# Performance work log

Measured on AMD Instinct MI355X. Metric: run time of the kernel, lower is better.

Reference implementation:

```python
"""Hybrid decoder trunk: short gated convolution layers (A) followed by stick-breaking attention layers (B) that share one cross-layer K/V (YOCO-style). Every layer also cross-attends into 256 memory tokens.

Inputs:  x   (BATCH, SEQ, D_MODEL) float32 residual stream
         mem (BATCH, N_MEM, D_MODEL) float32 memory tokens
         per-layer parameters, stacked along a leading layer axis
Output:  (BATCH, SEQ, D_MODEL) final-RMSNorm'd residual stream
"""
import math
import jax, jax.numpy as jnp
from jax import lax

D_MODEL = 1024
BATCH = 4
SEQ = 4096
DEPTH = 4

N_MEM = 256
HEAD_DIM = 64
MIX_WIDTH = D_MODEL
MEM_HEADS = 4
MEM_WIDTH = MEM_HEADS * HEAD_DIM
MAIN_WIDTH = MIX_WIDTH - MEM_WIDTH
SB_HEADS = MAIN_WIDTH // HEAD_DIM
CONV_WIDTH = 3
D_FF = -(-8 * D_MODEL // (3 * 256)) * 256
N_A_LAYERS = DEPTH // 2
N_B_LAYERS = DEPTH - N_A_LAYERS
BLOCK_Q = 128
EPS = 1e-6


def rmsnorm(x, g):
    xf = x.astype(jnp.float32)
    y = xf * lax.rsqrt(jnp.mean(xf * xf, axis=-1, keepdims=True) + EPS)
    return (y * g.astype(jnp.float32)).astype(x.dtype)


def causal_short_conv(u, w):
    c = u.shape[-1]
    return lax.conv_general_dilated(
        u, w[:, None, :].astype(u.dtype), window_strides=(1,),
        padding=[(CONV_WIDTH - 1, 0)],
        dimension_numbers=("NWC", "WIO", "NWC"),
        feature_group_count=c)


def memory_cross_attention(q, mem_k, mem_v):
    scale = 1.0 / math.sqrt(HEAD_DIM)
    s = jnp.einsum("bshd,bmhd->bhsm", q.astype(jnp.float32), mem_k.astype(jnp.float32)) * scale
    p = jax.nn.softmax(s, axis=-1)
    o = jnp.einsum("bhsm,bmhd->bshd", p, mem_v.astype(jnp.float32))
    return o.astype(q.dtype)


def stick_breaking_attention(q, k, v):
    b, s_len, h, d = q.shape
    scale = 1.0 / math.sqrt(d)
    qh = jnp.transpose(q, (0, 2, 1, 3)).astype(jnp.float32)
    kh = jnp.transpose(k, (0, 2, 1, 3)).astype(jnp.float32)
    vh = jnp.transpose(v, (0, 2, 1, 3)).astype(jnp.float32)
    outs = []
    for blk in range(s_len // BLOCK_Q):
        start = blk * BLOCK_Q
        end = start + BLOCK_Q
        qb = qh[:, :, start:end]
        kb = kh[:, :, :end]
        vb = vh[:, :, :end]
        z = jnp.einsum("bhtd,bhsd->bhts", qb, kb) * scale
        t_idx = start + jnp.arange(BLOCK_Q)[:, None]
        s_idx = jnp.arange(end)[None, :]
        causal = s_idx < t_idx
        log_not = jnp.where(causal, jax.nn.log_sigmoid(-z), 0.0)
        tail = lax.cumsum(log_not, axis=3, reverse=True) - log_not
        log_a = jax.nn.log_sigmoid(z) + tail
        a = jnp.where(causal, jnp.exp(log_a), 0.0)
        outs.append(jnp.einsum("bhts,bhsd->bhtd", a, vb))
    o = jnp.concatenate(outs, axis=2)
    return jnp.transpose(o, (0, 2, 1, 3)).astype(q.dtype)


def swiglu(h, w_gate, w_up, w_down):
    return (jax.nn.silu(h @ w_gate) * (h @ w_up)) @ w_down


def setup_inputs(seed: int = 0) -> dict:
    key = jax.random.key(seed)
    ks = jax.random.split(key, 16)
    f32 = jnp.float32

    def nrm(k, shape, fan_in):
        return jax.random.normal(k, shape, f32) * (fan_in ** -0.5)

    def gain(k, shape):
        return jnp.ones(shape, f32) + 0.02 * jax.random.normal(k, shape, f32)

    x = jax.random.normal(ks[0], (BATCH, SEQ, D_MODEL), f32)
    mem = jax.random.normal(ks[1], (BATCH, N_MEM, D_MODEL), f32)
    return {
        "x": x,
        "mem": mem,
        "mix_norm": gain(ks[2], (DEPTH, D_MODEL)),
        "a_in": nrm(ks[3], (N_A_LAYERS, D_MODEL, 3 * MAIN_WIDTH + MEM_WIDTH), D_MODEL),
        "conv_w": nrm(ks[4], (N_A_LAYERS, CONV_WIDTH, MAIN_WIDTH), CONV_WIDTH),
        "b_in": nrm(ks[5], (N_B_LAYERS, D_MODEL, MAIN_WIDTH + MEM_WIDTH), D_MODEL),
        "kv_norm": gain(ks[6], (D_MODEL,)),
        "w_kv_shared": nrm(ks[7], (D_MODEL, 2 * MAIN_WIDTH), D_MODEL),
        "w_mem_kv": nrm(ks[8], (DEPTH, D_MODEL, 2 * MEM_WIDTH), D_MODEL),
        "w_o": nrm(ks[9], (DEPTH, MIX_WIDTH, D_MODEL), MIX_WIDTH),
        "ffn_norm": gain(ks[10], (DEPTH, D_MODEL)),
        "w_gate": nrm(ks[11], (DEPTH, D_MODEL, D_FF), D_MODEL),
        "w_up": nrm(ks[12], (DEPTH, D_MODEL, D_FF), D_MODEL),
        "w_down": nrm(ks[13], (DEPTH, D_FF, D_MODEL), D_FF),
        "mem_norm": gain(ks[14], (D_MODEL,)),
        "final_norm": gain(ks[15], (D_MODEL,)),
    }


def reference(x, mem, mix_norm, a_in, conv_w, b_in, kv_norm, w_kv_shared, w_mem_kv,
              w_o, ffn_norm, w_gate, w_up, w_down, mem_norm, final_norm):
    b, s_len, _ = x.shape
    m_len = mem.shape[1]
    mem_n = rmsnorm(mem, mem_norm)
    k_sh = None
    v_sh = None
    for i in range(DEPTH):
        h = rmsnorm(x, mix_norm[i])
        mkv = (mem_n @ w_mem_kv[i]).reshape(b, m_len, 2, MEM_HEADS, HEAD_DIM)
        mem_k, mem_v = mkv[:, :, 0], mkv[:, :, 1]
        if i < N_A_LAYERS:
            p = h @ a_in[i]
            b_gate = p[..., :MAIN_WIDTH]
            c_gate = p[..., MAIN_WIDTH:2 * MAIN_WIDTH]
            u = p[..., 2 * MAIN_WIDTH:3 * MAIN_WIDTH]
            q_mem = p[..., 3 * MAIN_WIDTH:]
            y_main = b_gate * causal_short_conv(c_gate * u, conv_w[i])
        else:
            j = i - N_A_LAYERS
            p = h @ b_in[j]
            q_sb = p[..., :MAIN_WIDTH].reshape(b, s_len, SB_HEADS, HEAD_DIM)
            q_mem = p[..., MAIN_WIDTH:]
            y_main = stick_breaking_attention(q_sb, k_sh, v_sh).reshape(b, s_len, MAIN_WIDTH)
        y_mem = memory_cross_attention(
            q_mem.reshape(b, s_len, MEM_HEADS, HEAD_DIM), mem_k, mem_v
        ).reshape(b, s_len, MEM_WIDTH)
        x = x + jnp.concatenate([y_main, y_mem], axis=-1) @ w_o[i]
        x = x + swiglu(rmsnorm(x, ffn_norm[i]), w_gate[i], w_up[i], w_down[i])
        if i == N_A_LAYERS - 1:
            kv = (rmsnorm(x, kv_norm) @ w_kv_shared).reshape(b, s_len, 2, SB_HEADS, HEAD_DIM)
            k_sh, v_sh = kv[:, :, 0], kv[:, :, 1]
    return rmsnorm(x, final_norm)
```

## Files before the change

### kernel.hip

```cpp
#include <hip/hip_runtime.h>
#include <hip/hip_cooperative_groups.h>
#include <cstdio>
#include <cstdint>
namespace cg = cooperative_groups;

#define LAS __attribute__((address_space(3)))
typedef unsigned short bf16_t;
typedef short bf16x8 __attribute__((ext_vector_type(8)));
typedef short s16x4 __attribute__((ext_vector_type(4)));
typedef float f32x4 __attribute__((ext_vector_type(4)));
typedef float f32x16 __attribute__((ext_vector_type(16)));
typedef unsigned u32x4 __attribute__((ext_vector_type(4)));
typedef unsigned u32x2 __attribute__((ext_vector_type(2)));

constexpr int SEQ = 4096, NB = 4, TT = NB * SEQ, DM = 1024, NMEM = 256, MROWS = NB * NMEM, FF = 2816, MAINW = 768, MEMW = 256, NHSB = 12, NHM = 4;
constexpr int PA = 2560;
constexpr int PB = 1024;
constexpr float EPS = 1e-6f, LOG2E = 1.4426950408889634f, LN2 = 0.6931471805599453f;

constexpr size_t MiB = 1u << 20;
constexpr size_t WS_CTL = 0, CTL_ZERO_BYTES = 65536;
constexpr size_t WS_SSQX = 1 * MiB;
constexpr size_t WS_SSQM = 2 * MiB;
constexpr size_t WS_MEMB = 3 * MiB;
constexpr size_t WS_MK = 5 * MiB;
constexpr size_t WS_MVT = 7 * MiB;
constexpr size_t WS_MKVW = 9 * MiB;
constexpr size_t WS_WSLOT = 13 * MiB, SLOT_BYTES = 24 * MiB;
constexpr size_t SL_WIN = 0, SL_WO = 5 * MiB, SL_WGU = 7 * MiB, SL_WD = 18 * MiB;
constexpr size_t WS_XB = 61 * MiB;
constexpr size_t WS_KSH = 93 * MiB;
constexpr size_t WS_VT = 117 * MiB;
constexpr size_t WS_PACT = 141 * MiB;
constexpr size_t WS_END = 229 * MiB;

constexpr int NWAVES = 8, LDS_BYTES = 147456;

namespace pg8 {
constexpr int BM = 256, BK = 64, HALF = 128, HTB = HALF * BK * 2, STAGE_BYTES = 8 * HTB, NXCD = 8, WGM = 8;
__host__ __device__ __forceinline__ int lds_byte(int r, int c) { const int st = (r >> 4) * 2 + (c >> 5), rr = r & 15, cc = c & 31, ob = rr * 64 + cc * 2; return st * 1024 + (ob ^ (((ob >> 9) & 1) << 5)); }
__host__ __device__ __forceinline__ void stage_rc(int b, int& R, int& C) { const int st = b / 1024, sb = b % 1024, swz = sb ^ (((sb >> 9) & 1) << 5); R = (st >> 1) * 16 + swz / 64; C = (st & 1) * 32 + (swz % 64) / 2; }
__host__ __device__ __forceinline__ int perm32(int rho) { const int n = rho >> 4, i = rho & 15; return 8 * (i >> 2) + 4 * n + (i & 3); }

struct Unit { int pm, pn; };
struct Gemm { const bf16_t* A; const bf16_t* Bt; int M, N, K, lda; };

struct StaticOrder {
    int nM, nN, nwg, G, c;
    __host__ __device__ void init(int M, int N, int G_, int c_) { nM = M / BM; nN = N / BM; nwg = nM * nN; G = G_; c = c_; }
    __host__ __device__ bool next(int i, Unit& u) const {
        const long L = (long)i * G + c; if (L >= nwg) return false;
        int wgid = (int)L; { const int q = nwg / NXCD, r = nwg % NXCD, xcd = wgid % NXCD, off = wgid / NXCD; wgid = (xcd < r ? xcd * (q + 1) : r * (q + 1) + (xcd - r) * q) + off; }
        const int nig = WGM * nN, gid = wgid / nig, fm = gid * WGM, gsz = (nM - fm) < WGM ? (nM - fm) : WGM;
        u.pm = fm + ((wgid % nig) % gsz); u.pn = (wgid % nig) / gsz; return true;
    }
};

__device__ __forceinline__ unsigned cvt_pk_bf16(float lo, float hi) { unsigned r; asm volatile("v_cvt_pk_bf16_f32 %0, %1, %2" : "=v"(r) : "v"(lo), "v"(hi)); return r; }

__device__ __forceinline__ float row_rs(const float* ssq, int row, int fq) {
    const f32x4 p = *(const f32x4*)(ssq + (size_t)row * 16 + 4 * fq);
    float s = (p[0] + p[1]) + (p[2] + p[3]);
    s += __shfl_xor(s, 16); s += __shfl_xor(s, 32);
    return __builtin_amdgcn_rsqf(s * (1.0f / 1024.0f) + EPS);
}
__device__ __forceinline__ void store_tile_normal(const f32x4 (&acc)[2][2][4][2], const float (&rs)[2][4], bf16_t* base, int ld, int row0, int col0) {
#pragma unroll
    for (int ai = 0; ai < 2; ++ai)
#pragma unroll
        for (int m = 0; m < 4; ++m) { bf16_t* rowp = base + (size_t)(row0 + ai * HALF + m * 16) * ld + col0; const float s = rs[ai][m];
#pragma unroll
            for (int bj = 0; bj < 2; ++bj) { const f32x4 v0 = acc[ai][bj][m][0] * s, v1 = acc[ai][bj][m][1] * s;
                u32x4 w; w.x = cvt_pk_bf16(v0[0], v0[1]); w.y = cvt_pk_bf16(v0[2], v0[3]); w.z = cvt_pk_bf16(v1[0], v1[1]); w.w = cvt_pk_bf16(v1[2], v1[3]);
                *(u32x4*)(rowp + bj * HALF) = w; } }
}
__device__ __forceinline__ void store_tile_trans(const f32x4 (&acc)[2][2][4][2], const float (&rs)[2][4], bf16_t* OT, int sh, int nct, int row0, int col0) {
#pragma unroll
    for (int ai = 0; ai < 2; ++ai)
#pragma unroll
        for (int m = 0; m < 4; ++m) { const int row = row0 + ai * HALF + m * 16; const float s = rs[ai][m];
            const size_t rb = (size_t)(row >> sh) * nct; const int rr = row & ((1 << sh) - 1);
#pragma unroll
            for (int bj = 0; bj < 2; ++bj)
#pragma unroll
                for (int n = 0; n < 2; ++n) { const f32x4 v = acc[ai][bj][m][n] * s; const unsigned w0 = cvt_pk_bf16(v[0], v[1]), w1 = cvt_pk_bf16(v[2], v[3]);
                    const int c = col0 + bj * HALF + 4 * n;
                    OT[((rb + c + 0) << sh) + rr] = (bf16_t)(w0 & 0xffffu); OT[((rb + c + 1) << sh) + rr] = (bf16_t)(w0 >> 16);
                    OT[((rb + c + 2) << sh) + rr] = (bf16_t)(w1 & 0xffffu); OT[((rb + c + 3) << sh) + rr] = (bf16_t)(w1 >> 16); } }
}
struct EpiProj {
    static constexpr bool PERM = true;
    const float* ssq; bf16_t* O0; int ld0, nt0; bf16_t* O1; int ld1, nt1; bf16_t* OT; int sh, nct;
    __device__ __forceinline__ void operator()(const f32x4 (&acc)[2][2][4][2], const Unit& u, int wr, int wc, int fr, int fq) const {
        const int row0 = u.pm * BM + wr * 64 + fr; float rs[2][4];
#pragma unroll
        for (int ai = 0; ai < 2; ++ai)
#pragma unroll
            for (int m = 0; m < 4; ++m) rs[ai][m] = row_rs(ssq, row0 + ai * HALF + m * 16, fq);
        const int cw = wc * 32 + 8 * fq;
        if (u.pn < nt0) store_tile_normal(acc, rs, O0, ld0, row0, u.pn * BM + cw);
        else if (u.pn < nt0 + nt1) store_tile_normal(acc, rs, O1, ld1, row0, (u.pn - nt0) * BM + cw);
        else store_tile_trans(acc, rs, OT, sh, nct, row0, (u.pn - nt0 - nt1) * BM + cw);
    }
};
struct EpiMKV {
    static constexpr bool PERM = true;
    const float* ssq; bf16_t* MK; bf16_t* MVT;
    __device__ __forceinline__ void operator()(const f32x4 (&acc)[2][2][4][2], const Unit& u, int wr, int wc, int fr, int fq) const {
        const int row0 = u.pm * BM + wr * 64 + fr; float rs[2][4];
#pragma unroll
        for (int ai = 0; ai < 2; ++ai)
#pragma unroll
            for (int m = 0; m < 4; ++m) rs[ai][m] = row_rs(ssq, row0 + ai * HALF + m * 16, fq);
        const int cw = wc * 32 + 8 * fq, l = u.pn >> 1;
        if ((u.pn & 1) == 0) store_tile_normal(acc, rs, MK + (size_t)l * MROWS * 256, 256, row0, cw);
        else store_tile_trans(acc, rs, MVT + (size_t)l * MROWS * 256, 8, 256, row0, cw);
    }
};
struct EpiSwiGLU {
    static constexpr bool PERM = true;
    const float* ssq; bf16_t* O; int ldc;
    __device__ __forceinline__ void operator()(const f32x4 (&acc)[2][2][4][2], const Unit& u, int wr, int wc, int fr, int fq) const {
        const int row0 = u.pm * BM + wr * 64 + fr, col0 = u.pn * HALF + wc * 32 + 8 * fq;
#pragma unroll
        for (int ai = 0; ai < 2; ++ai)
#pragma unroll
            for (int m = 0; m < 4; ++m) { const int row = row0 + ai * HALF + m * 16; const float s = row_rs(ssq, row, fq);
                float o[8];
#pragma unroll
                for (int n = 0; n < 2; ++n)
#pragma unroll
                    for (int i = 0; i < 4; ++i) { const float g = acc[ai][0][m][n][i] * s, up = acc[ai][1][m][n][i] * s;
                        o[4 * n + i] = g * __builtin_amdgcn_rcpf(1.0f + __builtin_amdgcn_exp2f(-g * LOG2E)) * up; }
                u32x4 w; w.x = cvt_pk_bf16(o[0], o[1]); w.y = cvt_pk_bf16(o[2], o[3]); w.z = cvt_pk_bf16(o[4], o[5]); w.w = cvt_pk_bf16(o[6], o[7]);
                *(u32x4*)(O + (size_t)row * ldc + col0) = w; }
    }
};
struct EpiRes {
    static constexpr bool PERM = true;
    const float* base; float* out; bf16_t* xb; float* ssq;
    __device__ __forceinline__ void operator()(const f32x4 (&acc)[2][2][4][2], const Unit& u, int wr, int wc, int fr, int fq) const {
        const int row0 = u.pm * BM + wr * 64 + fr, col0 = u.pn * BM + wc * 32 + 8 * fq;
#pragma unroll
        for (int ai = 0; ai < 2; ++ai)
#pragma unroll
            for (int m = 0; m < 4; ++m) { const int row = row0 + ai * HALF + m * 16; const size_t off = (size_t)row * DM + col0; float sq = 0.f;
#pragma unroll
                for (int bj = 0; bj < 2; ++bj) { const f32x4 b0 = *(const f32x4*)(base + off + bj * HALF), b1 = *(const f32x4*)(base + off + bj * HALF + 4);
                    const f32x4 x0 = b0 + acc[ai][bj][m][0], x1 = b1 + acc[ai][bj][m][1];
                    *(f32x4*)(out + off + bj * HALF) = x0; *(f32x4*)(out + off + bj * HALF + 4) = x1;
                    u32x4 w; w.x = cvt_pk_bf16(x0[0], x0[1]); w.y = cvt_pk_bf16(x0[2], x0[3]); w.z = cvt_pk_bf16(x1[0], x1[1]); w.w = cvt_pk_bf16(x1[2], x1[3]);
                    *(u32x4*)(xb + off + bj * HALF) = w;
                    sq += (x0[0] * x0[0] + x0[1] * x0[1]) + (x0[2] * x0[2] + x0[3] * x0[3]) + (x1[0] * x1[0] + x1[1] * x1[1]) + (x1[2] * x1[2] + x1[3] * x1[3]); }
                sq += __shfl_xor(sq, 16); sq += __shfl_xor(sq, 32);
                if (fq == 0) ssq[(size_t)row * 16 + u.pn * 4 + wc] = sq; }
    }
};

template <class Epi, class Sched, bool ALIGN_EPI>
__device__ __forceinline__ void gemm_phase(LAS unsigned char* lds, const Gemm g, const Sched& S, const Epi& E) {
    int tid = threadIdx.x; asm volatile("" : "+v"(tid));
    const int wid = __builtin_amdgcn_readfirstlane(tid >> 6), lane = tid & 63, wr = wid >> 2, wc = wid & 3, fr = lane & 15, fq = lane >> 4;
    const int K = g.K, nt = K / BK;
    unsigned voffA[2], voffB[2];
#pragma unroll
    for (int i = 0; i < 2; ++i) { int R, C; stage_rc(tid * 16 + i * 8192, R, C); const int Rb = Epi::PERM ? ((R & ~31) + perm32(R & 31)) : R;
        voffA[i] = (unsigned)(R * g.lda + C) * 2u; voffB[i] = (unsigned)(Rb * K + C) * 2u; }
    const size_t kstep = (size_t)(BK * 2);
    const size_t hstepA = (size_t)HALF * g.lda * 2, hstepB = (size_t)HALF * K * 2;
    const size_t tstepA = 2 * hstepA, tstepB = 2 * hstepB;
    const unsigned ldsw = (unsigned)wid * 1024u;
    const int aoff = lds_byte(wr * 64 + fr, fq * 8), boff = lds_byte(wc * 32 + fr, fq * 8);
#define PG8_SA(b, h) (((b) * 2 + (h)) * HTB)
#define PG8_SB(b, h) ((4 + (b) * 2 + (h)) * HTB)
#define PG8_STAGE(bufoff, gbase, voff) do { _Pragma("unroll") for (int _i = 0; _i < 2; ++_i) \
        __builtin_amdgcn_global_load_lds((const unsigned*)((const char*)(gbase) + (voff)[_i]), (LAS unsigned*)(lds + (bufoff) + ldsw + _i * 8192), 16, 0, 0); } while (0)
#define PG8_LDA(dst, b, h) do { _Pragma("unroll") for (int m = 0; m < 4; ++m) _Pragma("unroll") for (int k = 0; k < 2; ++k) dst[m][k] = *(const LAS bf16x8*)(lds + PG8_SA(b, h) + aoff + m * 2048 + k * 1024); } while (0)
#define PG8_LDB(dst, b, h) do { _Pragma("unroll") for (int n = 0; n < 2; ++n) _Pragma("unroll") for (int k = 0; k < 2; ++k) dst[n][k] = *(const LAS bf16x8*)(lds + PG8_SB(b, h) + boff + n * 2048 + k * 1024); } while (0)
#define PG8_MMA(ai, bj, At, Bt) do { __builtin_amdgcn_s_setprio(1); _Pragma("unroll") for (int m = 0; m < 4; ++m) _Pragma("unroll") for (int n = 0; n < 2; ++n) _Pragma("unroll") for (int k = 0; k < 2; ++k) \
        acc[ai][bj][m][n] = __builtin_amdgcn_mfma_f32_16x16x32_bf16(Bt[n][k], At[m][k], acc[ai][bj][m][n], 0, 0, 0); __builtin_amdgcn_s_setprio(0); } while (0)
#define PG8_WAIT_V(n) asm volatile("s_waitcnt vmcnt(" #n ")" ::: "memory")
#define PG8_WAIT_L(n) asm volatile("s_waitcnt lgkmcnt(" #n ")" ::: "memory")
#define PG8_BAR __builtin_amdgcn_s_barrier()
#define PG8_SCHED __builtin_amdgcn_sched_barrier(0)
    Unit cur, nxt; int ui = 0;
    if (!S.next(0, cur)) return;
    f32x4 acc[2][2][4][2];
#pragma unroll
    for (int a = 0; a < 2; ++a)
#pragma unroll
        for (int b = 0; b < 2; ++b)
#pragma unroll
            for (int m = 0; m < 4; ++m)
#pragma unroll
                for (int n = 0; n < 2; ++n) acc[a][b][m][n] = (f32x4){0.f, 0.f, 0.f, 0.f};
    bf16x8 At[4][2], B0[2][2], B1[2][2];
    const char* cA = (const char*)g.A + (size_t)cur.pm * tstepA; const char* cB = (const char*)g.Bt + (size_t)cur.pn * tstepB;
    PG8_STAGE(PG8_SB(0, 0), cB, voffB); PG8_STAGE(PG8_SB(0, 1), cB + hstepB, voffB); PG8_STAGE(PG8_SA(0, 0), cA, voffA); PG8_STAGE(PG8_SA(0, 1), cA + hstepA, voffA);
    if (wr == 1) PG8_BAR;
    PG8_WAIT_V(2); PG8_BAR;
    PG8_STAGE(PG8_SB(1, 0), cB + kstep, voffB); PG8_STAGE(PG8_SA(1, 0), cA + kstep, voffA); PG8_STAGE(PG8_SB(1, 1), cB + hstepB + kstep, voffB);
    PG8_WAIT_V(6); PG8_BAR;
    for (;;) {
        const bool has_next = S.next(ui + 1, nxt);
        const char* nA = has_next ? (const char*)g.A + (size_t)nxt.pm * tstepA : cA; const char* nB = has_next ? (const char*)g.Bt + (size_t)nxt.pn * tstepB : cB;
        for (int t = 0; t < nt; t += 2) {
            const bool last = (t == nt - 2);
            const char* a1 = cA + (size_t)(t + 1) * kstep;
            const char* a2 = last ? nA : cA + (size_t)(t + 2) * kstep; const char* b2 = last ? nB : cB + (size_t)(t + 2) * kstep;
            const char* a3 = a2 + kstep; const char* b3 = b2 + kstep;
            PG8_LDB(B0, 0, 0); PG8_LDB(B1, 0, 1); PG8_SCHED; PG8_LDA(At, 0, 0); PG8_STAGE(PG8_SA(1, 1), a1 + hstepA, voffA);
            PG8_WAIT_V(8); PG8_WAIT_L(0); PG8_BAR; PG8_MMA(0, 0, At, B0); PG8_MMA(0, 1, At, B1); PG8_BAR; PG8_SCHED;
            PG8_LDA(At, 0, 1); PG8_STAGE(PG8_SB(0, 0), b2, voffB); PG8_STAGE(PG8_SB(0, 1), b2 + hstepB, voffB); PG8_STAGE(PG8_SA(0, 0), a2, voffA);
            PG8_WAIT_V(8); PG8_WAIT_L(0); PG8_BAR; PG8_MMA(1, 0, At, B0); PG8_MMA(1, 1, At, B1); PG8_BAR; PG8_SCHED;
            PG8_LDB(B0, 1, 0); PG8_LDB(B1, 1, 1); PG8_SCHED; PG8_LDA(At, 1, 0); PG8_STAGE(PG8_SA(0, 1), a2 + hstepA, voffA);
            PG8_WAIT_V(8); PG8_WAIT_L(0); PG8_BAR; PG8_MMA(0, 0, At, B0); PG8_MMA(0, 1, At, B1); PG8_BAR; PG8_SCHED;
            PG8_LDA(At, 1, 1); PG8_STAGE(PG8_SB(1, 0), b3, voffB); PG8_STAGE(PG8_SB(1, 1), b3 + hstepB, voffB); PG8_STAGE(PG8_SA(1, 0), a3, voffA);
            PG8_WAIT_V(8); PG8_WAIT_L(0); PG8_BAR; PG8_MMA(1, 0, At, B0); PG8_MMA(1, 1, At, B1); PG8_BAR; PG8_SCHED;
        }
        if constexpr (ALIGN_EPI) { if (wr == 0) PG8_BAR; }
        E(acc, cur, wr, wc, fr, fq);
        if (!has_next) break;
#pragma unroll
        for (int a = 0; a < 2; ++a)
#pragma unroll
            for (int b = 0; b < 2; ++b)
#pragma unroll
                for (int m = 0; m < 4; ++m)
#pragma unroll
                    for (int n = 0; n < 2; ++n) acc[a][b][m][n] = (f32x4){0.f, 0.f, 0.f, 0.f};
        cur = nxt; cA = nA; cB = nB; ++ui;
        if constexpr (ALIGN_EPI) { if (wr == 1) PG8_BAR; }
    }
    PG8_WAIT_V(0);
    if constexpr (!ALIGN_EPI) { if (wr == 0) PG8_BAR; }
    PG8_BAR;
#undef PG8_SA
#undef PG8_SB
#undef PG8_STAGE
#undef PG8_LDA
#undef PG8_LDB
#undef PG8_MMA
#undef PG8_WAIT_V
#undef PG8_WAIT_L
#undef PG8_BAR
#undef PG8_SCHED
}
}

__device__ __forceinline__ float wave_sum(float v) {
#pragma unroll
    for (int o = 1; o < 64; o <<= 1) v += __shfl_xor(v, o);
    return v;
}
__device__ __forceinline__ unsigned pk2(float lo, float hi) { return pg8::cvt_pk_bf16(lo, hi); }
__device__ __forceinline__ float bf_lo(unsigned w) { return __uint_as_float(w << 16); }
__device__ __forceinline__ float bf_hi(unsigned w) { return __uint_as_float(w & 0xffff0000u); }
__device__ __forceinline__ int crow(int r, int hi) { return (r & 3) + 8 * (r >> 2) + 4 * hi; }

__device__ __forceinline__ void tr_item(const float* W, int N, int k0, int n0, const float* gain, float scale, bf16_t* WT, int Kd, int drow0, LAS float* scr, int lane) {
#pragma unroll 8
    for (int i = 0; i < 32; ++i) { const int kk = 2 * i + (lane >> 5); const float g = gain ? gain[k0 + kk] * scale : scale;
        scr[kk * 33 + (lane & 31)] = W[(size_t)(k0 + kk) * N + n0 + (lane & 31)] * g; }
    asm volatile("s_waitcnt lgkmcnt(0)" ::: "memory");
    const int c = lane & 7;
#pragma unroll
    for (int j = 0; j < 4; ++j) { const int n = (lane >> 3) + 8 * j; const LAS float* s = scr + (8 * c) * 33 + n;
        u32x4 o; o.x = pk2(s[0 * 33], s[1 * 33]); o.y = pk2(s[2 * 33], s[3 * 33]); o.z = pk2(s[4 * 33], s[5 * 33]); o.w = pk2(s[6 * 33], s[7 * 33]);
        *(u32x4*)(WT + (size_t)(drow0 + n) * Kd + k0 + 8 * c) = o; }
    asm volatile("s_waitcnt lgkmcnt(0)" ::: "memory");
}
enum { MAP_ID = 0, MAP_AIN = 1, MAP_GATE = 2, MAP_UP = 3 };
__device__ __forceinline__ void conv_job(int& base, const float* W, int K, int N, const float* gain, float scale, bf16_t* WT, int Kd, int map, int row_off, LAS float* scr, int gw, int ngw, int lane) {
    const int nblk = N / 32, nitems = (K / 64) * nblk;
    int first = (gw - (base % ngw)); if (first < 0) first += ngw;
    for (int it = first; it < nitems; it += ngw) {
        const int kb = it / nblk, nb = it % nblk, n0 = 32 * nb; int drow0 = row_off + n0; float sc = scale;
        if (map == MAP_AIN) { if (n0 < 768) drow0 = n0; else if (n0 < 1536) drow0 = n0 - 768 + 1024; else if (n0 < 2304) drow0 = n0 - 1536 + 1792; else { drow0 = n0 - 2304 + 768; sc = 0.125f; } }
        else if (map == MAP_GATE) drow0 = (n0 >> 7) * 256 + (n0 & 127);
        else if (map == MAP_UP) drow0 = (n0 >> 7) * 256 + 128 + (n0 & 127);
        tr_item(W, N, 64 * kb, n0, gain, sc, WT, Kd, drow0, scr, lane);
    }
    base += nitems;
}

struct Args { const float* in[16]; float* out; unsigned char* ws; };

__device__ __forceinline__ void convert_layer(const Args& a, int l, int& base, LAS float* scr, int gw, int ngw, int lane) {
    unsigned char* slot = a.ws + WS_WSLOT + (size_t)(l & 1) * SLOT_BYTES;
    bf16_t* WIN = (bf16_t*)(slot + SL_WIN); bf16_t* WO = (bf16_t*)(slot + SL_WO); bf16_t* WGU = (bf16_t*)(slot + SL_WGU); bf16_t* WD = (bf16_t*)(slot + SL_WD);
    const float* mixg = a.in[2] + (size_t)l * DM; const float* ffng = a.in[10] + (size_t)l * DM;
    if (l < 2) conv_job(base, a.in[3] + (size_t)l * DM * PA, DM, PA, mixg, 1.0f, WIN, DM, MAP_AIN, 0, scr, gw, ngw, lane);
    else {
        conv_job(base, a.in[5] + (size_t)(l - 2) * DM * DM, DM, DM, mixg, 0.125f, WIN, DM, MAP_ID, 0, scr, gw, ngw, lane);
        if (l == 2) conv_job(base, a.in[7], DM, 2 * MAINW, a.in[6], 1.0f, WIN, DM, MAP_ID, DM, scr, gw, ngw, lane);
    }
    conv_job(base, a.in[9] + (size_t)l * DM * DM, DM, DM, nullptr, 1.0f, WO, DM, MAP_ID, 0, scr, gw, ngw, lane);
    conv_job(base, a.in[11] + (size_t)l * DM * FF, DM, FF, ffng, 1.0f, WGU, DM, MAP_GATE, 0, scr, gw, ngw, lane);
    conv_job(base, a.in[12] + (size_t)l * DM * FF, DM, FF, ffng, 1.0f, WGU, DM, MAP_UP, 0, scr, gw, ngw, lane);
    conv_job(base, a.in[13] + (size_t)l * FF * DM, FF, DM, nullptr, 1.0f, WD, FF, MAP_ID, 0, scr, gw, ngw, lane);
}

__device__ __forceinline__ void row_to_bf16_ssq(const float* xrow, bf16_t* orow, float* ssq16, int lane) {
    const f32x4* xr = (const f32x4*)xrow + lane; f32x4 v[4]; float s = 0.f;
#pragma unroll
    for (int j = 0; j < 4; ++j) { v[j] = xr[64 * j]; s += (v[j][0] * v[j][0] + v[j][1] * v[j][1]) + (v[j][2] * v[j][2] + v[j][3] * v[j][3]); }
    s = wave_sum(s);
    u32x2* o8 = (u32x2*)orow + lane;
#pragma unroll
    for (int j = 0; j < 4; ++j) { u32x2 w; w.x = pk2(v[j][0], v[j][1]); w.y = pk2(v[j][2], v[j][3]); o8[64 * j] = w; }
    if (lane < 4) *(f32x4*)(ssq16 + 4 * lane) = (f32x4){lane == 0 ? s : 0.f, 0.f, 0.f, 0.f};
}
__device__ __forceinline__ void final_row(float* xrow, const float* g, int lane) {
    f32x4* xr = (f32x4*)xrow + lane; const f32x4* gr = (const f32x4*)g + lane; f32x4 v[4]; float s = 0.f;
#pragma unroll
    for (int j = 0; j < 4; ++j) { v[j] = xr[64 * j]; s += (v[j][0] * v[j][0] + v[j][1] * v[j][1]) + (v[j][2] * v[j][2] + v[j][3] * v[j][3]); }
    s = wave_sum(s); const float rs = 1.0f / sqrtf(s * (1.0f / 1024.0f) + EPS);
#pragma unroll
    for (int j = 0; j < 4; ++j) xr[64 * j] = v[j] * rs * gr[64 * j];
}

__device__ __forceinline__ void conv_items(bf16_t* P, const float* cw, int gtid, int nthreads) {
    for (int it = gtid; it < (TT / 16) * 96; it += nthreads) {
        const int cgp = it % 96, ch = it / 96, row0 = ch * 16, c0 = cgp * 8, t0 = row0 & (SEQ - 1);
        float w0[8], w1[8], w2[8], p2[8], p1[8];
#pragma unroll
        for (int i = 0; i < 8; ++i) { w0[i] = cw[c0 + i]; w1[i] = cw[MAINW + c0 + i]; w2[i] = cw[2 * MAINW + c0 + i]; p2[i] = 0.f; p1[i] = 0.f; }
        if (t0 >= 2) {
            const bf16_t* r2 = P + (size_t)(row0 - 2) * PA; const bf16_t* r1 = P + (size_t)(row0 - 1) * PA;
            const u32x4 g2 = *(const u32x4*)(r2 + 1024 + c0), u2 = *(const u32x4*)(r2 + 1792 + c0), g1 = *(const u32x4*)(r1 + 1024 + c0), u1 = *(const u32x4*)(r1 + 1792 + c0);
#pragma unroll
            for (int i = 0; i < 4; ++i) { p2[2 * i] = bf_lo(g2[i]) * bf_lo(u2[i]); p2[2 * i + 1] = bf_hi(g2[i]) * bf_hi(u2[i]); p1[2 * i] = bf_lo(g1[i]) * bf_lo(u1[i]); p1[2 * i + 1] = bf_hi(g1[i]) * bf_hi(u1[i]); }
        }
#pragma unroll 4
        for (int i = 0; i < 16; ++i) {
            bf16_t* r = P + (size_t)(row0 + i) * PA;
            const u32x4 gg = *(const u32x4*)(r + 1024 + c0), uu = *(const u32x4*)(r + 1792 + c0), bb = *(const u32x4*)(r + c0);
            float cu[8], y[8];
#pragma unroll
            for (int j = 0; j < 4; ++j) { cu[2 * j] = bf_lo(gg[j]) * bf_lo(uu[j]); cu[2 * j + 1] = bf_hi(gg[j]) * bf_hi(uu[j]); }
#pragma unroll
            for (int j = 0; j < 4; ++j) { y[2 * j] = bf_lo(bb[j]) * (w0[2 * j] * p2[2 * j] + w1[2 * j] * p1[2 * j] + w2[2 * j] * cu[2 * j]);
                y[2 * j + 1] = bf_hi(bb[j]) * (w0[2 * j + 1] * p2[2 * j + 1] + w1[2 * j + 1] * p1[2 * j + 1] + w2[2 * j + 1] * cu[2 * j + 1]); }
            u32x4 o; o.x = pk2(y[0], y[1]); o.y = pk2(y[2], y[3]); o.z = pk2(y[4], y[5]); o.w = pk2(y[6], y[7]);
            *(u32x4*)(r + c0) = o;
#pragma unroll
            for (int j = 0; j < 8; ++j) { p2[j] = p1[j]; p1[j] = cu[j]; }
        }
    }
}

__device__ __forceinline__ float half_max(float m) { auto rr = __builtin_amdgcn_permlane32_swap(__float_as_uint(m), __float_as_uint(m), false, false); return fmaxf(__uint_as_float(rr[0]), __uint_as_float(rr[1])); }
__device__ __forceinline__ bf16x8 pack8(const f32x16& p, int s) {
    u32x4 w; w.x = pk2(p[8 * s + 0], p[8 * s + 1]); w.y = pk2(p[8 * s + 2], p[8 * s + 3]); w.z = pk2(p[8 * s + 4], p[8 * s + 5]); w.w = pk2(p[8 * s + 6], p[8 * s + 7]);
    return __builtin_bit_cast(bf16x8, w);
}
__device__ __forceinline__ bf16x8 vfrag(const bf16_t* p) {
    const s16x4 lo = *(const s16x4*)p, hi = *(const s16x4*)(p + 8);
    return (bf16x8){lo[0], lo[1], lo[2], lo[3], hi[0], hi[1], hi[2], hi[3]};
}
__device__ __forceinline__ void store_o(bf16_t* qp, const f32x16& o0, const f32x16& o1, float sc, int hi) {
#pragma unroll
    for (int g = 0; g < 4; ++g) { u32x2 w; w.x = pk2(o0[4 * g] * sc, o0[4 * g + 1] * sc); w.y = pk2(o0[4 * g + 2] * sc, o0[4 * g + 3] * sc); *(u32x2*)(qp + 8 * g + 4 * hi) = w; }
#pragma unroll
    for (int g = 0; g < 4; ++g) { u32x2 w; w.x = pk2(o1[4 * g] * sc, o1[4 * g + 1] * sc); w.y = pk2(o1[4 * g + 2] * sc, o1[4 * g + 3] * sc); *(u32x2*)(qp + 32 + 8 * g + 4 * hi) = w; }
}

__device__ __forceinline__ void mem_attn_item(bf16_t* P, int pitch, const bf16_t* MK, const bf16_t* MVT, int item, int lane) {
    const int qb = item & 127, hm = (item >> 7) & 3, b = item >> 9, r32 = lane & 31, hi = lane >> 5;
    bf16_t* qp = P + (size_t)(b * SEQ + qb * 32 + r32) * pitch + MAINW + hm * 64;
    bf16x8 qf[4];
#pragma unroll
    for (int d0 = 0; d0 < 4; ++d0) qf[d0] = *(const bf16x8*)(qp + d0 * 16 + hi * 8);
    const bf16_t* kp = MK + (size_t)(b * NMEM + r32) * 256 + hm * 64 + hi * 8;
    f32x16 sc[8];
#pragma unroll
    for (int mt = 0; mt < 8; ++mt) { f32x16 z = {};
#pragma unroll
        for (int d0 = 0; d0 < 4; ++d0) { const bf16x8 kf = *(const bf16x8*)(kp + (size_t)mt * 32 * 256 + d0 * 16); z = __builtin_amdgcn_mfma_f32_32x32x16_bf16(kf, qf[d0], z, 0, 0, 0); }
        sc[mt] = z; }
    float mx = -INFINITY;
#pragma unroll
    for (int mt = 0; mt < 8; ++mt)
#pragma unroll
        for (int r = 0; r < 16; ++r) mx = fmaxf(mx, sc[mt][r]);
    mx = half_max(mx);
    float l = 0.f;
#pragma unroll
    for (int mt = 0; mt < 8; ++mt)
#pragma unroll
        for (int r = 0; r < 16; ++r) { const float e = __builtin_amdgcn_exp2f((sc[mt][r] - mx) * LOG2E); sc[mt][r] = e; l += e; }
    { auto rr = __builtin_amdgcn_permlane32_swap(__float_as_uint(l), __float_as_uint(l), false, false); l = __uint_as_float(rr[0]) + __uint_as_float(rr[1]); }
    f32x16 o0 = {}, o1 = {};
    const bf16_t* vp = MVT + (size_t)((b * NHM + hm) * 64 + r32) * NMEM + 4 * hi;
#pragma unroll
    for (int mt = 0; mt < 8; ++mt)
#pragma unroll
        for (int s = 0; s < 2; ++s) { const bf16x8 pf = pack8(sc[mt], s);
            o0 = __builtin_amdgcn_mfma_f32_32x32x16_bf16(vfrag(vp + mt * 32 + 16 * s), pf, o0, 0, 0, 0);
            o1 = __builtin_amdgcn_mfma_f32_32x32x16_bf16(vfrag(vp + 32 * NMEM + mt * 32 + 16 * s), pf, o1, 0, 0, 0); }
    store_o(qp, o0, o1, 1.0f / l, hi);
}

__device__ __forceinline__ void sb_attn_item(bf16_t* P, const bf16_t* Ksh, const bf16_t* VT, int item, int lane) {
    const int qb = item & 127, bh = item >> 7, h = bh % NHSB, b = bh / NHSB, r32 = lane & 31, hi = lane >> 5;
    bf16_t* qp = P + (size_t)(b * SEQ + qb * 32 + r32) * PB + h * 64;
    bf16x8 qf[4];
#pragma unroll
    for (int d0 = 0; d0 < 4; ++d0) qf[d0] = *(const bf16x8*)(qp + d0 * 16 + hi * 8);
    const bf16_t* kbase = Ksh + (size_t)(b * SEQ + r32) * MAINW + h * 64 + hi * 8;
    const bf16_t* vbase = VT + (size_t)((b * NHSB + h) * 64 + r32) * SEQ + 4 * hi;
    float C = 0.f; f32x16 o0 = {}, o1 = {};
    for (int kt = qb; kt >= 0; --kt) {
        const bf16_t* kp = kbase + (size_t)kt * 32 * MAINW;
        f32x16 z = {};
#pragma unroll
        for (int d0 = 0; d0 < 4; ++d0) { const bf16x8 kf = *(const bf16x8*)(kp + d0 * 16); z = __builtin_amdgcn_mfma_f32_32x32x16_bf16(kf, qf[d0], z, 0, 0, 0); }
        const bf16x8 v00 = vfrag(vbase + kt * 32), v01 = vfrag(vbase + kt * 32 + 16), v10 = vfrag(vbase + 32 * SEQ + kt * 32), v11 = vfrag(vbase + 32 * SEQ + kt * 32 + 16);
        const bool diag = (kt == qb);
        float ln[16], zl[16];
#pragma unroll
        for (int r = 0; r < 16; ++r) { const float zz = z[r], e = __builtin_amdgcn_exp2f(-fabsf(zz) * LOG2E), sp = fmaxf(zz, 0.f) + LN2 * __builtin_amdgcn_logf(1.0f + e);
            const bool valid = !diag || (crow(r, hi) < r32);
            ln[r] = valid ? -sp : 0.f; zl[r] = valid ? (zz - sp) : -INFINITY; }
        float G0[4], G1[4];
#pragma unroll
        for (int g = 0; g < 4; ++g) { const float gs = (ln[4 * g] + ln[4 * g + 1]) + (ln[4 * g + 2] + ln[4 * g + 3]);
            const float ot = __shfl_xor(gs, 32); G0[g] = hi ? ot : gs; G1[g] = hi ? gs : ot; }
        float R = C;
        f32x16 a;
#pragma unroll
        for (int g = 3; g >= 0; --g) {
            float tl = R + (hi == 0 ? G1[g] : 0.f);
            a[4 * g + 3] = __builtin_amdgcn_exp2f((zl[4 * g + 3] + tl) * LOG2E); tl += ln[4 * g + 3];
            a[4 * g + 2] = __builtin_amdgcn_exp2f((zl[4 * g + 2] + tl) * LOG2E); tl += ln[4 * g + 2];
            a[4 * g + 1] = __builtin_amdgcn_exp2f((zl[4 * g + 1] + tl) * LOG2E); tl += ln[4 * g + 1];
            a[4 * g + 0] = __builtin_amdgcn_exp2f((zl[4 * g + 0] + tl) * LOG2E);
            R += G0[g] + G1[g];
        }
        C = R;
        const bf16x8 p0 = pack8(a, 0), p1 = pack8(a, 1);
        o0 = __builtin_amdgcn_mfma_f32_32x32x16_bf16(v00, p0, o0, 0, 0, 0); o0 = __builtin_amdgcn_mfma_f32_32x32x16_bf16(v01, p1, o0, 0, 0, 0);
        o1 = __builtin_amdgcn_mfma_f32_32x32x16_bf16(v10, p0, o1, 0, 0, 0); o1 = __builtin_amdgcn_mfma_f32_32x32x16_bf16(v11, p1, o1, 0, 0, 0);
        if (__all(C < -110.0f)) break;
    }
    store_o(qp, o0, o1, 1.0f, hi);
}

#define XB_TMO      128
#define XB_XCNT(j)  (256  + 64 * (j))
#define XB_XSUB(j)  (1280 + 64 * (j))
#define XB_XGEN(j)  (2304 + 64 * (j))
#define XB_TOP      3328
#define XB_TOPGEN   3392
#define XCD_BAR_WORDS 3456
#define XB_SPIN_CAP (1u << 18)
__device__ __forceinline__ unsigned xb_ld(unsigned* p)              { return __hip_atomic_load(p, __ATOMIC_RELAXED, __HIP_MEMORY_SCOPE_AGENT); }
__device__ __forceinline__ unsigned xb_add(unsigned* p, unsigned v) { return __hip_atomic_fetch_add(p, v, __ATOMIC_RELAXED, __HIP_MEMORY_SCOPE_AGENT); }
__device__ __forceinline__ unsigned xb_xcc_id() { return (unsigned)__builtin_amdgcn_s_getreg((3 << 11) | 20) & 0xFu; }
#define XB_SPIN(cond, bar) do { unsigned _sp = 0; while (cond) { __builtin_amdgcn_s_sleep(1); \
    if ((++_sp & 255u) == 0u) { if (xb_ld(&(bar)[XB_TMO])) break; if (_sp > XB_SPIN_CAP) { atomicAdd(&(bar)[XB_TMO], 1u); break; } } } } while (0)
struct XcdBarrier { unsigned* bar; unsigned x; volatile LAS unsigned* st; };
__device__ __forceinline__ XcdBarrier xcd_barrier_post(unsigned* bar, volatile LAS unsigned* st) {
    XcdBarrier b; b.bar = bar; b.x = xb_xcc_id(); b.st = st;
    if (threadIdx.x == 0) (void)xb_add(&bar[XB_XCNT(b.x)], 1u);
    return b;
}
__device__ __forceinline__ void xcd_barrier_complete(unsigned* bar, unsigned x, unsigned& nloc, unsigned& nx) {
    const unsigned G = gridDim.x * gridDim.y * gridDim.z;
    unsigned sum, cnt, mine, sp = 0u;
    for (;;) {
        sum = 0u; cnt = 0u; mine = 0u;
#pragma unroll
        for (unsigned j = 0; j < 16; ++j) { const unsigned c = xb_ld(&bar[XB_XCNT(j)]); sum += c; cnt += (c > 0u) ? 1u : 0u; mine = (j == x) ? c : mine; }
        if (sum == G) break;
        __builtin_amdgcn_s_sleep(1);
        if ((++sp & 255u) == 0u) { if (xb_ld(&bar[XB_TMO])) break; if (sp > XB_SPIN_CAP) { atomicAdd(&bar[XB_TMO], 1u); break; } }
    }
    nloc = mine > 0u ? mine : 1u; nx = cnt > 0u ? cnt : 1u;
}
__device__ __forceinline__ void xcd_barrier(const XcdBarrier& b) {
    asm volatile("s_waitcnt vmcnt(0)" ::: "memory");
    __syncthreads();
    if (threadIdx.x == 0) {
        unsigned* bar = b.bar;
        __builtin_amdgcn_s_waitcnt(0);
        unsigned nloc = b.st[0], nx = b.st[1];
        if (nloc == 0u) { xcd_barrier_complete(bar, b.x, nloc, nx); b.st[0] = nloc; b.st[1] = nx; }
        const unsigned old = xb_add(&bar[XB_XSUB(b.x)], 1u);
        const unsigned gen = old / nloc;
        if (old + 1u == (gen + 1u) * nloc) {
            __builtin_amdgcn_fence(__ATOMIC_RELEASE, "agent");
            asm volatile("s_waitcnt vmcnt(0)" ::: "memory");
            const unsigned og = xb_add(&bar[XB_TOP], 1u);
            const unsigned tg = og / nx;
            if (og + 1u == (tg + 1u) * nx) xb_add(&bar[XB_TOPGEN], 1u);
            else XB_SPIN(xb_ld(&bar[XB_TOPGEN]) == tg, bar);
            __builtin_amdgcn_fence(__ATOMIC_ACQUIRE, "agent");
            xb_add(&bar[XB_XGEN(b.x)], 1u);
            asm volatile("s_waitcnt vmcnt(0)" ::: "memory");
        } else {
            XB_SPIN(xb_ld(&bar[XB_XGEN(b.x)]) == gen, bar);
            __builtin_amdgcn_fence(__ATOMIC_ACQUIRE, "agent");
            asm volatile("s_waitcnt vmcnt(0)" ::: "memory");
        }
    }
    __syncthreads();
}

__global__ void __launch_bounds__(NWAVES * 64, 2) fwd_megakernel(Args a) {
    extern __shared__ __attribute__((aligned(16))) unsigned char lds_raw[];
    cg::grid_group grid = cg::this_grid();
    LAS unsigned char* lds = (LAS unsigned char*)lds_raw;
    const int tid = threadIdx.x, lane = tid & 63, wave = __builtin_amdgcn_readfirstlane(tid >> 6);
    const int G = gridDim.x, bx = blockIdx.x;
    const int gw = bx * NWAVES + wave, ngw = G * NWAVES, gtid = bx * (NWAVES * 64) + tid, nthreads = G * NWAVES * 64;
    unsigned char* ws = a.ws;
    float* X = a.out;
    float* SSQX = (float*)(ws + WS_SSQX); float* SSQM = (float*)(ws + WS_SSQM);
    bf16_t* MEMB = (bf16_t*)(ws + WS_MEMB); bf16_t* MK = (bf16_t*)(ws + WS_MK); bf16_t* MVT = (bf16_t*)(ws + WS_MVT); bf16_t* MKVW = (bf16_t*)(ws + WS_MKVW);
    bf16_t* XB = (bf16_t*)(ws + WS_XB); bf16_t* KSH = (bf16_t*)(ws + WS_KSH); bf16_t* VT = (bf16_t*)(ws + WS_VT); bf16_t* PACT = (bf16_t*)(ws + WS_PACT);
    LAS float* scr = (LAS float*)(lds + wave * 16384);
    volatile LAS unsigned* MISC = (volatile LAS unsigned*)(lds + 131072 + 320);
    if (tid < 32) MISC[tid] = 0u;
    __syncthreads();
    const XcdBarrier bar = xcd_barrier_post((unsigned*)(ws + WS_CTL) + 4096, MISC + 8);

    {
        int base = 0;
#pragma unroll 1
        for (int l = 0; l < 4; ++l) conv_job(base, a.in[8] + (size_t)l * DM * 512, DM, 512, a.in[14], 1.0f, MKVW, DM, MAP_ID, l * 512, scr, gw, ngw, lane);
        convert_layer(a, 0, base, scr, gw, ngw, lane);
        convert_layer(a, 1, base, scr, gw, ngw, lane);
        for (int m = gw; m < TT; m += ngw) row_to_bf16_ssq(a.in[0] + (size_t)m * DM, XB + (size_t)m * DM, SSQX + (size_t)m * 16, lane);
        for (int m = gw; m < MROWS; m += ngw) row_to_bf16_ssq(a.in[1] + (size_t)m * DM, MEMB + (size_t)m * DM, SSQM + (size_t)m * 16, lane);
    }
    grid.sync();

#pragma unroll 1
    for (int l = 0; l < 4; ++l) {
        unsigned char* slot = ws + WS_WSLOT + (size_t)(l & 1) * SLOT_BYTES;
        const bf16_t* WIN = (const bf16_t*)(slot + SL_WIN); const bf16_t* WO = (const bf16_t*)(slot + SL_WO); const bf16_t* WGU = (const bf16_t*)(slot + SL_WGU); const bf16_t* WD = (const bf16_t*)(slot + SL_WD);
        const int pitch = (l < 2) ? PA : PB;
        if (l == 0) {
            pg8::Gemm g{MEMB, MKVW, MROWS, 2048, DM, DM}; pg8::StaticOrder S; S.init(MROWS, 2048, G, bx);
            pg8::EpiMKV E{SSQM, MK, MVT};
            pg8::gemm_phase<pg8::EpiMKV, pg8::StaticOrder, true>(lds, g, S, E);
        }
        {
            const int N = (l == 3) ? 1024 : 2560;
            pg8::Gemm g{XB, WIN, TT, N, DM, DM}; pg8::StaticOrder S; S.init(TT, N, G, bx);
            pg8::EpiProj E{SSQX, PACT, pitch, (l < 2) ? 10 : 4, KSH, MAINW, (l < 2) ? 0 : 3, VT, 12, MAINW};
            pg8::gemm_phase<pg8::EpiProj, pg8::StaticOrder, true>(lds, g, S, E);
        }
        xcd_barrier(bar);
        {
            int tid2 = threadIdx.x; asm volatile("" : "+v"(tid2)); const int lane2 = tid2 & 63, gtid2 = bx * (NWAVES * 64) + tid2;
            if (l < 2) conv_items(PACT, a.in[4] + (size_t)l * 3 * MAINW, gtid2, nthreads);
            else for (int it = gw; it < NB * NHSB * 128; it += ngw) sb_attn_item(PACT, KSH, VT, it, lane2);
            for (int it = gw; it < NB * NHM * 128; it += ngw) mem_attn_item(PACT, pitch, MK + (size_t)l * MROWS * 256, MVT + (size_t)l * MROWS * 256, it, lane2);
            if (l == 1 || l == 2) { int base = 0; convert_layer(a, l + 1, base, scr, gw, ngw, lane2); }
        }
        xcd_barrier(bar);
        {
            pg8::Gemm g{PACT, WO, TT, DM, DM, pitch}; pg8::StaticOrder S; S.init(TT, DM, G, bx);
            pg8::EpiRes E{(l == 0) ? a.in[0] : (const float*)X, X, XB, SSQX};
            pg8::gemm_phase<pg8::EpiRes, pg8::StaticOrder, true>(lds, g, S, E);
        }
        xcd_barrier(bar);
        {
            pg8::Gemm g{XB, WGU, TT, 2 * FF, DM, DM}; pg8::StaticOrder S; S.init(TT, 2 * FF, G, bx);
            pg8::EpiSwiGLU E{SSQX, PACT, FF};
            pg8::gemm_phase<pg8::EpiSwiGLU, pg8::StaticOrder, true>(lds, g, S, E);
        }
        xcd_barrier(bar);
        {
            pg8::Gemm g{PACT, WD, TT, DM, FF, FF}; pg8::StaticOrder S; S.init(TT, DM, G, bx);
            pg8::EpiRes E{X, X, XB, SSQX};
            pg8::gemm_phase<pg8::EpiRes, pg8::StaticOrder, true>(lds, g, S, E);
        }
        xcd_barrier(bar);
    }
    for (int m = gw; m < TT; m += ngw) final_row(X + (size_t)m * DM, a.in[15], lane);
}

extern "C" void kernel_launch(void* const* d_in, const int* in_sizes, int n_in, void* d_out, int out_size, void* d_ws, size_t ws_size, hipStream_t stream) {
    static int grid = 0;
    if (grid == 0) {
        if (n_in != 16 || out_size != TT * DM || ws_size < WS_END) { fprintf(stderr, "kernel_launch: unexpected shapes (n_in %d, out %d, ws %zu)\n", n_in, out_size, ws_size); grid = -1; return; }
        int dev = 0, cus = 0, per_cu = 0;
        hipGetDevice(&dev); hipDeviceGetAttribute(&cus, hipDeviceAttributeMultiprocessorCount, dev);
        hipFuncSetAttribute((const void*)fwd_megakernel, hipFuncAttributeMaxDynamicSharedMemorySize, LDS_BYTES);
        hipOccupancyMaxActiveBlocksPerMultiprocessor(&per_cu, (const void*)fwd_megakernel, NWAVES * 64, LDS_BYTES);
        (void)hipGetLastError();
        if (per_cu < 1) per_cu = 1;
        grid = cus;
    }
    if (grid < 0) return;
    if (hipMemsetAsync((char*)d_ws + WS_CTL, 0, CTL_ZERO_BYTES, stream) != hipSuccess) { fprintf(stderr, "kernel_launch: memset failed\n"); return; }
    Args a{};
    for (int i = 0; i < 16; ++i) a.in[i] = (const float*)d_in[i];
    a.out = (float*)d_out; a.ws = (unsigned char*)d_ws;
    void* args[] = {&a};
    hipError_t e = hipLaunchCooperativeKernel((const void*)fwd_megakernel, dim3(grid), dim3(NWAVES * 64), args, LDS_BYTES, stream);
    if (e != hipSuccess) fprintf(stderr, "cooperative launch failed: %s (grid %d)\n", hipGetErrorString(e), grid);
}
```

Before: 2.263 ms.

## Store K/V in MFMA fragment layout and software-prefetch attention and epilogue loads

The projection and memory-KV epilogues now write K and V directly in a per-head, per-32-key-tile fragment order. The attention loops can then load contiguous 16-byte fragments, and they prefetch the next tile's K/V registers while the current tile runs, instead of strided gathers. Alongside this, the residual add moves into the accumulator init, rsqrt row scales and several row loops are batch-loaded behind sched_barriers, the conv loop is batched by four rows, the weight transpose preloads values, and bf16 packing uses a builtin conversion. These changes raise register pressure and add several unrelated scheduling tweaks.

New measurement: 1.886 ms. 1.2x faster.

```diff
diff --git a/kernel.hip b/kernel.hip
--- a/kernel.hip
+++ b/kernel.hip
@@ -56,7 +56,8 @@
     }
 };
 
-__device__ __forceinline__ unsigned cvt_pk_bf16(float lo, float hi) { unsigned r; asm volatile("v_cvt_pk_bf16_f32 %0, %1, %2" : "=v"(r) : "v"(lo), "v"(hi)); return r; }
+typedef float f32x2_t __attribute__((ext_vector_type(2))); typedef __bf16 bf16x2_t __attribute__((ext_vector_type(2)));
+__device__ __forceinline__ unsigned cvt_pk_bf16(float lo, float hi) { const f32x2_t v = {lo, hi}; const bf16x2_t b = __builtin_convertvector(v, bf16x2_t); return __builtin_bit_cast(unsigned, b); }
 
 __device__ __forceinline__ float row_rs(const float* ssq, int row, int fq) {
     const f32x4 p = *(const f32x4*)(ssq + (size_t)row * 16 + 4 * fq);
@@ -64,6 +65,19 @@
     s += __shfl_xor(s, 16); s += __shfl_xor(s, 32);
     return __builtin_amdgcn_rsqf(s * (1.0f / 1024.0f) + EPS);
 }
+__device__ __forceinline__ void load_rs8(const float* ssq, int row0, int fq, float (&rs)[2][4]) {
+    f32x4 p[2][4];
+#pragma unroll
+    for (int ai = 0; ai < 2; ++ai)
+#pragma unroll
+        for (int m = 0; m < 4; ++m) p[ai][m] = *(const f32x4*)(ssq + (size_t)(row0 + ai * HALF + m * 16) * 16 + 4 * fq);
+    __builtin_amdgcn_sched_barrier(0);
+#pragma unroll
+    for (int ai = 0; ai < 2; ++ai)
+#pragma unroll
+        for (int m = 0; m < 4; ++m) { float s = (p[ai][m][0] + p[ai][m][1]) + (p[ai][m][2] + p[ai][m][3]); s += __shfl_xor(s, 16); s += __shfl_xor(s, 32); rs[ai][m] = __builtin_amdgcn_rsqf(s * (1.0f / 1024.0f) + EPS); }
+    __builtin_amdgcn_sched_barrier(0);
+}
 __device__ __forceinline__ void store_tile_normal(const f32x4 (&acc)[2][2][4][2], const float (&rs)[2][4], bf16_t* base, int ld, int row0, int col0) {
 #pragma unroll
     for (int ai = 0; ai < 2; ++ai)
@@ -74,58 +88,91 @@
                 u32x4 w; w.x = cvt_pk_bf16(v0[0], v0[1]); w.y = cvt_pk_bf16(v0[2], v0[3]); w.z = cvt_pk_bf16(v1[0], v1[1]); w.w = cvt_pk_bf16(v1[2], v1[3]);
                 *(u32x4*)(rowp + bj * HALF) = w; } }
 }
-__device__ __forceinline__ void store_tile_trans(const f32x4 (&acc)[2][2][4][2], const float (&rs)[2][4], bf16_t* OT, int sh, int nct, int row0, int col0) {
+__device__ __forceinline__ void store_tile_kfrag(const f32x4 (&acc)[2][2][4][2], const float (&rs)[2][4], bf16_t* OK, int sh, int nh, int ntile, int row0, int col0) {
 #pragma unroll
     for (int ai = 0; ai < 2; ++ai)
 #pragma unroll
         for (int m = 0; m < 4; ++m) { const int row = row0 + ai * HALF + m * 16; const float s = rs[ai][m];
-            const size_t rb = (size_t)(row >> sh) * nct; const int rr = row & ((1 << sh) - 1);
-#pragma unroll
-            for (int bj = 0; bj < 2; ++bj)
+            const int b = row >> sh, t = row & ((1 << sh) - 1), kt = t >> 5, r32 = t & 31;
+#pragma unroll
+            for (int bj = 0; bj < 2; ++bj) { const int c = col0 + bj * HALF, h = c >> 6, dch = (c & 63) >> 3;
+                const f32x4 v0 = acc[ai][bj][m][0] * s, v1 = acc[ai][bj][m][1] * s;
+                u32x4 w; w.x = cvt_pk_bf16(v0[0], v0[1]); w.y = cvt_pk_bf16(v0[2], v0[3]); w.z = cvt_pk_bf16(v1[0], v1[1]); w.w = cvt_pk_bf16(v1[2], v1[3]);
+                *(u32x4*)(OK + ((((size_t)(b * nh + h) * ntile + kt) * 8 + dch) * 32 + r32) * 8) = w; } }
+}
+__device__ __forceinline__ void store_tile_vfrag(const f32x4 (&acc)[2][2][4][2], const float (&rs)[2][4], bf16_t* OV, int sh, int nh, int ntile, int row0, int col0) {
+#pragma unroll
+    for (int ai = 0; ai < 2; ++ai)
+#pragma unroll
+        for (int m = 0; m < 4; ++m) { const int row = row0 + ai * HALF + m * 16; const float s = rs[ai][m];
+            const int b = row >> sh, t = row & ((1 << sh) - 1), kt = t >> 5, k = t & 31, ks = k >> 4, khi = (k >> 2) & 1, kj = (k & 3) | (((k >> 3) & 1) << 2);
+#pragma unroll
+            for (int bj = 0; bj < 2; ++bj) { const int c = col0 + bj * HALF, h = c >> 6, d = c & 63, dh = d >> 5, r0 = d & 31;
+                bf16_t* tp = OV + (((size_t)(b * nh + h) * ntile + kt) * 2048) + ((((dh * 2 + ks) * 2 + khi) * 32 + r0) * 8 + kj);
 #pragma unroll
                 for (int n = 0; n < 2; ++n) { const f32x4 v = acc[ai][bj][m][n] * s; const unsigned w0 = cvt_pk_bf16(v[0], v[1]), w1 = cvt_pk_bf16(v[2], v[3]);
-                    const int c = col0 + bj * HALF + 4 * n;
-                    OT[((rb + c + 0) << sh) + rr] = (bf16_t)(w0 & 0xffffu); OT[((rb + c + 1) << sh) + rr] = (bf16_t)(w0 >> 16);
-                    OT[((rb + c + 2) << sh) + rr] = (bf16_t)(w1 & 0xffffu); OT[((rb + c + 3) << sh) + rr] = (bf16_t)(w1 >> 16); } }
+                    tp[(4 * n + 0) * 8] = (bf16_t)(w0 & 0xffffu); tp[(4 * n + 1) * 8] = (bf16_t)(w0 >> 16); tp[(4 * n + 2) * 8] = (bf16_t)(w1 & 0xffffu); tp[(4 * n + 3) * 8] = (bf16_t)(w1 >> 16); } } }
 }
 struct EpiProj {
     static constexpr bool PERM = true;
-    const float* ssq; bf16_t* O0; int ld0, nt0; bf16_t* O1; int ld1, nt1; bf16_t* OT; int sh, nct;
+    __device__ __forceinline__ void init(f32x4 (&acc)[2][2][4][2], const Unit&, int, int, int, int) const {
+#pragma unroll
+        for (int a = 0; a < 2; ++a)
+#pragma unroll
+            for (int b = 0; b < 2; ++b)
+#pragma unroll
+                for (int m = 0; m < 4; ++m)
+#pragma unroll
+                    for (int n = 0; n < 2; ++n) acc[a][b][m][n] = (f32x4){0.f, 0.f, 0.f, 0.f};
+    }
+    const float* ssq; bf16_t* O0; int ld0, nt0; bf16_t* OKF; int nt1; bf16_t* OVF;
     __device__ __forceinline__ void operator()(const f32x4 (&acc)[2][2][4][2], const Unit& u, int wr, int wc, int fr, int fq) const {
-        const int row0 = u.pm * BM + wr * 64 + fr; float rs[2][4];
-#pragma unroll
-        for (int ai = 0; ai < 2; ++ai)
-#pragma unroll
-            for (int m = 0; m < 4; ++m) rs[ai][m] = row_rs(ssq, row0 + ai * HALF + m * 16, fq);
+        const int row0 = u.pm * BM + wr * 64 + fr; float rs[2][4]; load_rs8(ssq, row0, fq, rs);
         const int cw = wc * 32 + 8 * fq;
         if (u.pn < nt0) store_tile_normal(acc, rs, O0, ld0, row0, u.pn * BM + cw);
-        else if (u.pn < nt0 + nt1) store_tile_normal(acc, rs, O1, ld1, row0, (u.pn - nt0) * BM + cw);
-        else store_tile_trans(acc, rs, OT, sh, nct, row0, (u.pn - nt0 - nt1) * BM + cw);
+        else if (u.pn < nt0 + nt1) store_tile_kfrag(acc, rs, OKF, 12, NHSB, SEQ / 32, row0, (u.pn - nt0) * BM + cw);
+        else store_tile_vfrag(acc, rs, OVF, 12, NHSB, SEQ / 32, row0, (u.pn - nt0 - nt1) * BM + cw);
     }
 };
 struct EpiMKV {
     static constexpr bool PERM = true;
+    __device__ __forceinline__ void init(f32x4 (&acc)[2][2][4][2], const Unit&, int, int, int, int) const {
+#pragma unroll
+        for (int a = 0; a < 2; ++a)
+#pragma unroll
+            for (int b = 0; b < 2; ++b)
+#pragma unroll
+                for (int m = 0; m < 4; ++m)
+#pragma unroll
+                    for (int n = 0; n < 2; ++n) acc[a][b][m][n] = (f32x4){0.f, 0.f, 0.f, 0.f};
+    }
     const float* ssq; bf16_t* MK; bf16_t* MVT;
     __device__ __forceinline__ void operator()(const f32x4 (&acc)[2][2][4][2], const Unit& u, int wr, int wc, int fr, int fq) const {
-        const int row0 = u.pm * BM + wr * 64 + fr; float rs[2][4];
-#pragma unroll
-        for (int ai = 0; ai < 2; ++ai)
-#pragma unroll
-            for (int m = 0; m < 4; ++m) rs[ai][m] = row_rs(ssq, row0 + ai * HALF + m * 16, fq);
+        const int row0 = u.pm * BM + wr * 64 + fr; float rs[2][4]; load_rs8(ssq, row0, fq, rs);
         const int cw = wc * 32 + 8 * fq, l = u.pn >> 1;
-        if ((u.pn & 1) == 0) store_tile_normal(acc, rs, MK + (size_t)l * MROWS * 256, 256, row0, cw);
-        else store_tile_trans(acc, rs, MVT + (size_t)l * MROWS * 256, 8, 256, row0, cw);
+        if ((u.pn & 1) == 0) store_tile_kfrag(acc, rs, MK + (size_t)l * MROWS * 256, 8, NHM, NMEM / 32, row0, cw);
+        else store_tile_vfrag(acc, rs, MVT + (size_t)l * MROWS * 256, 8, NHM, NMEM / 32, row0, cw);
     }
 };
 struct EpiSwiGLU {
     static constexpr bool PERM = true;
+    __device__ __forceinline__ void init(f32x4 (&acc)[2][2][4][2], const Unit&, int, int, int, int) const {
+#pragma unroll
+        for (int a = 0; a < 2; ++a)
+#pragma unroll
+            for (int b = 0; b < 2; ++b)
+#pragma unroll
+                for (int m = 0; m < 4; ++m)
+#pragma unroll
+                    for (int n = 0; n < 2; ++n) acc[a][b][m][n] = (f32x4){0.f, 0.f, 0.f, 0.f};
+    }
     const float* ssq; bf16_t* O; int ldc;
     __device__ __forceinline__ void operator()(const f32x4 (&acc)[2][2][4][2], const Unit& u, int wr, int wc, int fr, int fq) const {
-        const int row0 = u.pm * BM + wr * 64 + fr, col0 = u.pn * HALF + wc * 32 + 8 * fq;
+        const int row0 = u.pm * BM + wr * 64 + fr, col0 = u.pn * HALF + wc * 32 + 8 * fq; float rs[2][4]; load_rs8(ssq, row0, fq, rs);
 #pragma unroll
         for (int ai = 0; ai < 2; ++ai)
 #pragma unroll
-            for (int m = 0; m < 4; ++m) { const int row = row0 + ai * HALF + m * 16; const float s = row_rs(ssq, row, fq);
+            for (int m = 0; m < 4; ++m) { const int row = row0 + ai * HALF + m * 16; const float s = rs[ai][m];
                 float o[8];
 #pragma unroll
                 for (int n = 0; n < 2; ++n)
@@ -139,6 +186,15 @@
 struct EpiRes {
     static constexpr bool PERM = true;
     const float* base; float* out; bf16_t* xb; float* ssq;
+    __device__ __forceinline__ void init(f32x4 (&acc)[2][2][4][2], const Unit& u, int wr, int wc, int fr, int fq) const {
+        const int row0 = u.pm * BM + wr * 64 + fr, col0 = u.pn * BM + wc * 32 + 8 * fq;
+#pragma unroll
+        for (int ai = 0; ai < 2; ++ai)
+#pragma unroll
+            for (int m = 0; m < 4; ++m) { const size_t off = (size_t)(row0 + ai * HALF + m * 16) * DM + col0;
+#pragma unroll
+                for (int bj = 0; bj < 2; ++bj) { acc[ai][bj][m][0] = *(const f32x4*)(base + off + bj * HALF); acc[ai][bj][m][1] = *(const f32x4*)(base + off + bj * HALF + 4); } }
+    }
     __device__ __forceinline__ void operator()(const f32x4 (&acc)[2][2][4][2], const Unit& u, int wr, int wc, int fr, int fq) const {
         const int row0 = u.pm * BM + wr * 64 + fr, col0 = u.pn * BM + wc * 32 + 8 * fq;
 #pragma unroll
@@ -146,8 +202,7 @@
 #pragma unroll
             for (int m = 0; m < 4; ++m) { const int row = row0 + ai * HALF + m * 16; const size_t off = (size_t)row * DM + col0; float sq = 0.f;
 #pragma unroll
-                for (int bj = 0; bj < 2; ++bj) { const f32x4 b0 = *(const f32x4*)(base + off + bj * HALF), b1 = *(const f32x4*)(base + off + bj * HALF + 4);
-                    const f32x4 x0 = b0 + acc[ai][bj][m][0], x1 = b1 + acc[ai][bj][m][1];
+                for (int bj = 0; bj < 2; ++bj) { const f32x4 x0 = acc[ai][bj][m][0], x1 = acc[ai][bj][m][1];
                     *(f32x4*)(out + off + bj * HALF) = x0; *(f32x4*)(out + off + bj * HALF + 4) = x1;
                     u32x4 w; w.x = cvt_pk_bf16(x0[0], x0[1]); w.y = cvt_pk_bf16(x0[2], x0[3]); w.z = cvt_pk_bf16(x1[0], x1[1]); w.w = cvt_pk_bf16(x1[2], x1[3]);
                     *(u32x4*)(xb + off + bj * HALF) = w;
@@ -186,14 +241,7 @@
     Unit cur, nxt; int ui = 0;
     if (!S.next(0, cur)) return;
     f32x4 acc[2][2][4][2];
-#pragma unroll
-    for (int a = 0; a < 2; ++a)
-#pragma unroll
-        for (int b = 0; b < 2; ++b)
-#pragma unroll
-            for (int m = 0; m < 4; ++m)
-#pragma unroll
-                for (int n = 0; n < 2; ++n) acc[a][b][m][n] = (f32x4){0.f, 0.f, 0.f, 0.f};
+    E.init(acc, cur, wr, wc, fr, fq);
     bf16x8 At[4][2], B0[2][2], B1[2][2];
     const char* cA = (const char*)g.A + (size_t)cur.pm * tstepA; const char* cB = (const char*)g.Bt + (size_t)cur.pn * tstepB;
     PG8_STAGE(PG8_SB(0, 0), cB, voffB); PG8_STAGE(PG8_SB(0, 1), cB + hstepB, voffB); PG8_STAGE(PG8_SA(0, 0), cA, voffA); PG8_STAGE(PG8_SA(0, 1), cA + hstepA, voffA);
@@ -221,14 +269,7 @@
         if constexpr (ALIGN_EPI) { if (wr == 0) PG8_BAR; }
         E(acc, cur, wr, wc, fr, fq);
         if (!has_next) break;
-#pragma unroll
-        for (int a = 0; a < 2; ++a)
-#pragma unroll
-            for (int b = 0; b < 2; ++b)
-#pragma unroll
-                for (int m = 0; m < 4; ++m)
-#pragma unroll
-                    for (int n = 0; n < 2; ++n) acc[a][b][m][n] = (f32x4){0.f, 0.f, 0.f, 0.f};
+        E.init(acc, nxt, wr, wc, fr, fq);
         cur = nxt; cA = nA; cB = nB; ++ui;
         if constexpr (ALIGN_EPI) { if (wr == 1) PG8_BAR; }
     }
@@ -259,9 +300,12 @@
 __device__ __forceinline__ int crow(int r, int hi) { return (r & 3) + 8 * (r >> 2) + 4 * hi; }
 
 __device__ __forceinline__ void tr_item(const float* W, int N, int k0, int n0, const float* gain, float scale, bf16_t* WT, int Kd, int drow0, LAS float* scr, int lane) {
-#pragma unroll 8
-    for (int i = 0; i < 32; ++i) { const int kk = 2 * i + (lane >> 5); const float g = gain ? gain[k0 + kk] * scale : scale;
-        scr[kk * 33 + (lane & 31)] = W[(size_t)(k0 + kk) * N + n0 + (lane & 31)] * g; }
+    float wv[32]; const float gl = gain ? gain[k0 + lane] * scale : scale;
+#pragma unroll
+    for (int i = 0; i < 32; ++i) wv[i] = W[(size_t)(k0 + 2 * i + (lane >> 5)) * N + n0 + (lane & 31)];
+    __builtin_amdgcn_sched_barrier(0);
+#pragma unroll
+    for (int i = 0; i < 32; ++i) { const float g0 = __shfl(gl, 2 * i), g1 = __shfl(gl, 2 * i + 1); scr[(2 * i + (lane >> 5)) * 33 + (lane & 31)] = wv[i] * ((lane >> 5) ? g1 : g0); }
     asm volatile("s_waitcnt lgkmcnt(0)" ::: "memory");
     const int c = lane & 7;
 #pragma unroll
@@ -304,7 +348,10 @@
 __device__ __forceinline__ void row_to_bf16_ssq(const float* xrow, bf16_t* orow, float* ssq16, int lane) {
     const f32x4* xr = (const f32x4*)xrow + lane; f32x4 v[4]; float s = 0.f;
 #pragma unroll
-    for (int j = 0; j < 4; ++j) { v[j] = xr[64 * j]; s += (v[j][0] * v[j][0] + v[j][1] * v[j][1]) + (v[j][2] * v[j][2] + v[j][3] * v[j][3]); }
+    for (int j = 0; j < 4; ++j) v[j] = xr[64 * j];
+    __builtin_amdgcn_sched_barrier(0);
+#pragma unroll
+    for (int j = 0; j < 4; ++j) s += (v[j][0] * v[j][0] + v[j][1] * v[j][1]) + (v[j][2] * v[j][2] + v[j][3] * v[j][3]);
     s = wave_sum(s);
     u32x2* o8 = (u32x2*)orow + lane;
 #pragma unroll
@@ -314,10 +361,16 @@
 __device__ __forceinline__ void final_row(float* xrow, const float* g, int lane) {
     f32x4* xr = (f32x4*)xrow + lane; const f32x4* gr = (const f32x4*)g + lane; f32x4 v[4]; float s = 0.f;
 #pragma unroll
-    for (int j = 0; j < 4; ++j) { v[j] = xr[64 * j]; s += (v[j][0] * v[j][0] + v[j][1] * v[j][1]) + (v[j][2] * v[j][2] + v[j][3] * v[j][3]); }
+    for (int j = 0; j < 4; ++j) v[j] = xr[64 * j];
+    f32x4 gv[4];
+#pragma unroll
+    for (int j = 0; j < 4; ++j) gv[j] = gr[64 * j];
+    __builtin_amdgcn_sched_barrier(0);
+#pragma unroll
+    for (int j = 0; j < 4; ++j) s += (v[j][0] * v[j][0] + v[j][1] * v[j][1]) + (v[j][2] * v[j][2] + v[j][3] * v[j][3]);
     s = wave_sum(s); const float rs = 1.0f / sqrtf(s * (1.0f / 1024.0f) + EPS);
 #pragma unroll
-    for (int j = 0; j < 4; ++j) xr[64 * j] = v[j] * rs * gr[64 * j];
+    for (int j = 0; j < 4; ++j) xr[64 * j] = v[j] * rs * gv[j];
 }
 
 __device__ __forceinline__ void conv_items(bf16_t* P, const float* cw, int gtid, int nthreads) {
@@ -332,20 +385,25 @@
 #pragma unroll
             for (int i = 0; i < 4; ++i) { p2[2 * i] = bf_lo(g2[i]) * bf_lo(u2[i]); p2[2 * i + 1] = bf_hi(g2[i]) * bf_hi(u2[i]); p1[2 * i] = bf_lo(g1[i]) * bf_lo(u1[i]); p1[2 * i + 1] = bf_hi(g1[i]) * bf_hi(u1[i]); }
         }
-#pragma unroll 4
-        for (int i = 0; i < 16; ++i) {
-            bf16_t* r = P + (size_t)(row0 + i) * PA;
-            const u32x4 gg = *(const u32x4*)(r + 1024 + c0), uu = *(const u32x4*)(r + 1792 + c0), bb = *(const u32x4*)(r + c0);
-            float cu[8], y[8];
-#pragma unroll
-            for (int j = 0; j < 4; ++j) { cu[2 * j] = bf_lo(gg[j]) * bf_lo(uu[j]); cu[2 * j + 1] = bf_hi(gg[j]) * bf_hi(uu[j]); }
-#pragma unroll
-            for (int j = 0; j < 4; ++j) { y[2 * j] = bf_lo(bb[j]) * (w0[2 * j] * p2[2 * j] + w1[2 * j] * p1[2 * j] + w2[2 * j] * cu[2 * j]);
-                y[2 * j + 1] = bf_hi(bb[j]) * (w0[2 * j + 1] * p2[2 * j + 1] + w1[2 * j + 1] * p1[2 * j + 1] + w2[2 * j + 1] * cu[2 * j + 1]); }
-            u32x4 o; o.x = pk2(y[0], y[1]); o.y = pk2(y[2], y[3]); o.z = pk2(y[4], y[5]); o.w = pk2(y[6], y[7]);
-            *(u32x4*)(r + c0) = o;
-#pragma unroll
-            for (int j = 0; j < 8; ++j) { p2[j] = p1[j]; p1[j] = cu[j]; }
+#pragma unroll 1
+        for (int i0 = 0; i0 < 16; i0 += 4) {
+            u32x4 gg[4], uu[4], bb[4];
+#pragma unroll
+            for (int j = 0; j < 4; ++j) { const bf16_t* r = P + (size_t)(row0 + i0 + j) * PA; gg[j] = *(const u32x4*)(r + 1024 + c0); uu[j] = *(const u32x4*)(r + 1792 + c0); bb[j] = *(const u32x4*)(r + c0); }
+            __builtin_amdgcn_sched_barrier(0);
+#pragma unroll
+            for (int j = 0; j < 4; ++j) {
+                float cu[8], y[8];
+#pragma unroll
+                for (int q = 0; q < 4; ++q) { cu[2 * q] = bf_lo(gg[j][q]) * bf_lo(uu[j][q]); cu[2 * q + 1] = bf_hi(gg[j][q]) * bf_hi(uu[j][q]); }
+#pragma unroll
+                for (int q = 0; q < 4; ++q) { y[2 * q] = bf_lo(bb[j][q]) * (w0[2 * q] * p2[2 * q] + w1[2 * q] * p1[2 * q] + w2[2 * q] * cu[2 * q]);
+                    y[2 * q + 1] = bf_hi(bb[j][q]) * (w0[2 * q + 1] * p2[2 * q + 1] + w1[2 * q + 1] * p1[2 * q + 1] + w2[2 * q + 1] * cu[2 * q + 1]); }
+                u32x4 o; o.x = pk2(y[0], y[1]); o.y = pk2(y[2], y[3]); o.z = pk2(y[4], y[5]); o.w = pk2(y[6], y[7]);
+                *(u32x4*)(P + (size_t)(row0 + i0 + j) * PA + c0) = o;
+#pragma unroll
+                for (int q = 0; q < 8; ++q) { p2[q] = p1[q]; p1[q] = cu[q]; }
+            }
         }
     }
 }
@@ -369,16 +427,32 @@
 __device__ __forceinline__ void mem_attn_item(bf16_t* P, int pitch, const bf16_t* MK, const bf16_t* MVT, int item, int lane) {
     const int qb = item & 127, hm = (item >> 7) & 3, b = item >> 9, r32 = lane & 31, hi = lane >> 5;
     bf16_t* qp = P + (size_t)(b * SEQ + qb * 32 + r32) * pitch + MAINW + hm * 64;
-    bf16x8 qf[4];
+    const bf16_t* kp = MK + (size_t)(b * NHM + hm) * (NMEM / 32) * 2048 + (hi * 32 + r32) * 8;
+    const bf16_t* vp = MVT + (size_t)(b * NHM + hm) * (NMEM / 32) * 2048 + (hi * 32 + r32) * 8;
+    bf16x8 qf[4], kc[4], kn[4];
 #pragma unroll
     for (int d0 = 0; d0 < 4; ++d0) qf[d0] = *(const bf16x8*)(qp + d0 * 16 + hi * 8);
-    const bf16_t* kp = MK + (size_t)(b * NMEM + r32) * 256 + hm * 64 + hi * 8;
+#pragma unroll
+    for (int d0 = 0; d0 < 4; ++d0) kc[d0] = *(const bf16x8*)(kp + d0 * 512);
     f32x16 sc[8];
 #pragma unroll
-    for (int mt = 0; mt < 8; ++mt) { f32x16 z = {};
-#pragma unroll
-        for (int d0 = 0; d0 < 4; ++d0) { const bf16x8 kf = *(const bf16x8*)(kp + (size_t)mt * 32 * 256 + d0 * 16); z = __builtin_amdgcn_mfma_f32_32x32x16_bf16(kf, qf[d0], z, 0, 0, 0); }
-        sc[mt] = z; }
+    for (int mt = 0; mt < 8; ++mt) {
+        if (mt < 7) {
+#pragma unroll
+            for (int d0 = 0; d0 < 4; ++d0) kn[d0] = *(const bf16x8*)(kp + (mt + 1) * 2048 + d0 * 512); }
+        __builtin_amdgcn_sched_barrier(0);
+        f32x16 z = {};
+#pragma unroll
+        for (int d0 = 0; d0 < 4; ++d0) z = __builtin_amdgcn_mfma_f32_32x32x16_bf16(kc[d0], qf[d0], z, 0, 0, 0);
+        sc[mt] = z;
+        __builtin_amdgcn_sched_barrier(0);
+#pragma unroll
+        for (int d0 = 0; d0 < 4; ++d0) kc[d0] = kn[d0];
+    }
+    bf16x8 vc[4], vn[4];
+#pragma unroll
+    for (int i = 0; i < 4; ++i) vc[i] = *(const bf16x8*)(vp + (2 * (i & 1) + (i >> 1)) * 512);
+    __builtin_amdgcn_sched_barrier(0);
     float mx = -INFINITY;
 #pragma unroll
     for (int mt = 0; mt < 8; ++mt)
@@ -392,31 +466,45 @@
         for (int r = 0; r < 16; ++r) { const float e = __builtin_amdgcn_exp2f((sc[mt][r] - mx) * LOG2E); sc[mt][r] = e; l += e; }
     { auto rr = __builtin_amdgcn_permlane32_swap(__float_as_uint(l), __float_as_uint(l), false, false); l = __uint_as_float(rr[0]) + __uint_as_float(rr[1]); }
     f32x16 o0 = {}, o1 = {};
-    const bf16_t* vp = MVT + (size_t)((b * NHM + hm) * 64 + r32) * NMEM + 4 * hi;
-#pragma unroll
-    for (int mt = 0; mt < 8; ++mt)
-#pragma unroll
-        for (int s = 0; s < 2; ++s) { const bf16x8 pf = pack8(sc[mt], s);
-            o0 = __builtin_amdgcn_mfma_f32_32x32x16_bf16(vfrag(vp + mt * 32 + 16 * s), pf, o0, 0, 0, 0);
-            o1 = __builtin_amdgcn_mfma_f32_32x32x16_bf16(vfrag(vp + 32 * NMEM + mt * 32 + 16 * s), pf, o1, 0, 0, 0); }
+#pragma unroll
+    for (int mt = 0; mt < 8; ++mt) {
+        if (mt < 7) {
+#pragma unroll
+            for (int i = 0; i < 4; ++i) vn[i] = *(const bf16x8*)(vp + (mt + 1) * 2048 + (2 * (i & 1) + (i >> 1)) * 512); }
+        __builtin_amdgcn_sched_barrier(0);
+        const bf16x8 p0 = pack8(sc[mt], 0), p1 = pack8(sc[mt], 1);
+        o0 = __builtin_amdgcn_mfma_f32_32x32x16_bf16(vc[0], p0, o0, 0, 0, 0); o1 = __builtin_amdgcn_mfma_f32_32x32x16_bf16(vc[1], p0, o1, 0, 0, 0);
+        o0 = __builtin_amdgcn_mfma_f32_32x32x16_bf16(vc[2], p1, o0, 0, 0, 0); o1 = __builtin_amdgcn_mfma_f32_32x32x16_bf16(vc[3], p1, o1, 0, 0, 0);
+        __builtin_amdgcn_sched_barrier(0);
+#pragma unroll
+        for (int i = 0; i < 4; ++i) vc[i] = vn[i];
+    }
     store_o(qp, o0, o1, 1.0f / l, hi);
 }
 
 __device__ __forceinline__ void sb_attn_item(bf16_t* P, const bf16_t* Ksh, const bf16_t* VT, int item, int lane) {
     const int qb = item & 127, bh = item >> 7, h = bh % NHSB, b = bh / NHSB, r32 = lane & 31, hi = lane >> 5;
     bf16_t* qp = P + (size_t)(b * SEQ + qb * 32 + r32) * PB + h * 64;
-    bf16x8 qf[4];
+    const bf16_t* kbase = Ksh + (size_t)(b * NHSB + h) * (SEQ / 32) * 2048 + (hi * 32 + r32) * 8;
+    const bf16_t* vbase = VT + (size_t)(b * NHSB + h) * (SEQ / 32) * 2048 + (hi * 32 + r32) * 8;
+    bf16x8 qf[4], kc[4], vc[4], kn[4], vn[4];
 #pragma unroll
     for (int d0 = 0; d0 < 4; ++d0) qf[d0] = *(const bf16x8*)(qp + d0 * 16 + hi * 8);
-    const bf16_t* kbase = Ksh + (size_t)(b * SEQ + r32) * MAINW + h * 64 + hi * 8;
-    const bf16_t* vbase = VT + (size_t)((b * NHSB + h) * 64 + r32) * SEQ + 4 * hi;
+#pragma unroll
+    for (int d0 = 0; d0 < 4; ++d0) kc[d0] = *(const bf16x8*)(kbase + qb * 2048 + d0 * 512);
+#pragma unroll
+    for (int i = 0; i < 4; ++i) vc[i] = *(const bf16x8*)(vbase + qb * 2048 + (2 * (i & 1) + (i >> 1)) * 512);
     float C = 0.f; f32x16 o0 = {}, o1 = {};
     for (int kt = qb; kt >= 0; --kt) {
-        const bf16_t* kp = kbase + (size_t)kt * 32 * MAINW;
+        const int ktn = kt > 0 ? kt - 1 : 0;
+#pragma unroll
+        for (int d0 = 0; d0 < 4; ++d0) kn[d0] = *(const bf16x8*)(kbase + ktn * 2048 + d0 * 512);
+#pragma unroll
+        for (int i = 0; i < 4; ++i) vn[i] = *(const bf16x8*)(vbase + ktn * 2048 + (2 * (i & 1) + (i >> 1)) * 512);
+        __builtin_amdgcn_sched_barrier(0);
         f32x16 z = {};
 #pragma unroll
-        for (int d0 = 0; d0 < 4; ++d0) { const bf16x8 kf = *(const bf16x8*)(kp + d0 * 16); z = __builtin_amdgcn_mfma_f32_32x32x16_bf16(kf, qf[d0], z, 0, 0, 0); }
-        const bf16x8 v00 = vfrag(vbase + kt * 32), v01 = vfrag(vbase + kt * 32 + 16), v10 = vfrag(vbase + 32 * SEQ + kt * 32), v11 = vfrag(vbase + 32 * SEQ + kt * 32 + 16);
+        for (int d0 = 0; d0 < 4; ++d0) z = __builtin_amdgcn_mfma_f32_32x32x16_bf16(kc[d0], qf[d0], z, 0, 0, 0);
         const bool diag = (kt == qb);
         float ln[16], zl[16];
 #pragma unroll
@@ -440,8 +528,11 @@
         }
         C = R;
         const bf16x8 p0 = pack8(a, 0), p1 = pack8(a, 1);
-        o0 = __builtin_amdgcn_mfma_f32_32x32x16_bf16(v00, p0, o0, 0, 0, 0); o0 = __builtin_amdgcn_mfma_f32_32x32x16_bf16(v01, p1, o0, 0, 0, 0);
-        o1 = __builtin_amdgcn_mfma_f32_32x32x16_bf16(v10, p0, o1, 0, 0, 0); o1 = __builtin_amdgcn_mfma_f32_32x32x16_bf16(v11, p1, o1, 0, 0, 0);
+        o0 = __builtin_amdgcn_mfma_f32_32x32x16_bf16(vc[0], p0, o0, 0, 0, 0); o1 = __builtin_amdgcn_mfma_f32_32x32x16_bf16(vc[1], p0, o1, 0, 0, 0);
+        o0 = __builtin_amdgcn_mfma_f32_32x32x16_bf16(vc[2], p1, o0, 0, 0, 0); o1 = __builtin_amdgcn_mfma_f32_32x32x16_bf16(vc[3], p1, o1, 0, 0, 0);
+        __builtin_amdgcn_sched_barrier(0);
+#pragma unroll
+        for (int i = 0; i < 4; ++i) { kc[i] = kn[i]; vc[i] = vn[i]; }
         if (__all(C < -110.0f)) break;
     }
     store_o(qp, o0, o1, 1.0f, hi);
@@ -550,7 +641,7 @@
         {
             const int N = (l == 3) ? 1024 : 2560;
             pg8::Gemm g{XB, WIN, TT, N, DM, DM}; pg8::StaticOrder S; S.init(TT, N, G, bx);
-            pg8::EpiProj E{SSQX, PACT, pitch, (l < 2) ? 10 : 4, KSH, MAINW, (l < 2) ? 0 : 3, VT, 12, MAINW};
+            pg8::EpiProj E{SSQX, PACT, pitch, (l < 2) ? 10 : 4, KSH, (l < 2) ? 0 : 3, VT};
             pg8::gemm_phase<pg8::EpiProj, pg8::StaticOrder, true>(lds, g, S, E);
         }
         xcd_barrier(bar);
```
